# Kernel tuning notes

Measured on AMD Instinct MI355X. Metric: run time of the kernel, lower is better.

## Reference

```python
import jax, jax.numpy as jnp
from jax import lax

D_MODEL = 4096
BATCH = 1
SEQ = 16384
DEPTH = 1
DEC_BATCH = 16
DEC_SEQ = 16
PAST_LEN = 2048

CHUNK = 64
N_META = 16
HEAD_DIM = 128
D_MIX = D_MODEL
D_ATTN = D_MIX // 2
D_RNN = D_MIX - D_ATTN
N_HEADS = D_ATTN // HEAD_DIM
N_KV = N_HEADS // 4
GROUP = N_HEADS // N_KV
N_RNN_BLOCKS = 16
RNN_BLOCK = D_RNN // N_RNN_BLOCKS
RNN_CONV_W = 4
LRU_C = 8.0
D_FF = 3 * D_MODEL
FFN_CONV_W = 3
Q_BLOCK = 128
EPS = 1e-6
FORGET_BIAS = 3.0

COL_X = 0
COL_Y = COL_X + D_RNN
COL_Q = COL_Y + D_RNN
COL_K = COL_Q + D_ATTN
COL_V = COL_K + N_KV * HEAD_DIM
COL_F = COL_V + N_KV * HEAD_DIM
IN_COLS = COL_F + N_HEADS


def rms_norm(x, g):
    xf = x.astype(jnp.float32)
    y = xf * lax.rsqrt(jnp.mean(xf * xf, axis=-1, keepdims=True) + EPS) * g.astype(jnp.float32)
    return y.astype(x.dtype)


def causal_dwconv(x, buf, w, b):
    width = w.shape[0]
    T = x.shape[1]
    xp = jnp.concatenate([buf.astype(x.dtype), x], axis=1)
    out = b
    for k in range(width):
        out = out + w[k] * xp[:, k:k + T]
    return out.astype(x.dtype), xp[:, xp.shape[1] - (width - 1):]


def rg_lru(x, h0, w_a, b_a, w_x, b_x, lam):
    B, T, _ = x.shape
    xf = x.astype(jnp.float32)
    xb = xf.reshape(B, T, N_RNN_BLOCKS, RNN_BLOCK)
    r = jax.nn.sigmoid(jnp.einsum('btnc,ncd->btnd', xb, w_a.astype(jnp.float32))
                       + b_a.astype(jnp.float32).reshape(N_RNN_BLOCKS, RNN_BLOCK)).reshape(B, T, D_RNN)
    i = jax.nn.sigmoid(jnp.einsum('btnc,ncd->btnd', xb, w_x.astype(jnp.float32))
                       + b_x.astype(jnp.float32).reshape(N_RNN_BLOCKS, RNN_BLOCK)).reshape(B, T, D_RNN)
    log_a = -LRU_C * r * jax.nn.softplus(-lam.astype(jnp.float32))
    a = jnp.exp(log_a)
    bterm = jnp.sqrt(-jnp.expm1(2.0 * log_a)) * (i * xf)
    bterm = bterm.at[:, 0].add(a[:, 0] * h0.astype(jnp.float32))

    def combine(left, right):
        a1, b1 = left
        a2, b2 = right
        return a1 * a2, a2 * b1 + b2

    _, h = lax.associative_scan(combine, (a, bterm), axis=1)
    return h.astype(x.dtype), h[:, -1]


def fox_block(qg, cq, qpos, kf, ckT, vf):
    s = jnp.einsum('bqgrd,bsgd->bgrqs', qg, kf) * (HEAD_DIM ** -0.5)
    bias = cq.transpose(0, 2, 3, 1)[..., :, None] - ckT[..., None, :]
    mask = jnp.arange(kf.shape[1])[None, :] <= qpos[:, None]
    p = jax.nn.softmax(jnp.where(mask, s + bias, -jnp.inf), axis=-1)
    return jnp.einsum('bgrqs,bsgd->bqgrd', p, vf)


def fox_attention_prompt(q, k, v, logf):
    B, T = q.shape[:2]
    n_blk = -(-T // Q_BLOCK)
    pad = n_blk * Q_BLOCK - T
    c = jnp.cumsum(logf, axis=1).reshape(B, T, N_KV, GROUP)
    ckT = c.transpose(0, 2, 3, 1)
    kf = k.astype(jnp.float32)
    vf = v.astype(jnp.float32)
    qb = jnp.pad(q.astype(jnp.float32).reshape(B, T, N_KV, GROUP, HEAD_DIM),
                 ((0, 0), (0, pad), (0, 0), (0, 0), (0, 0)))
    qb = qb.reshape(B, n_blk, Q_BLOCK, N_KV, GROUP, HEAD_DIM).swapaxes(0, 1)
    cb = jnp.pad(c, ((0, 0), (0, pad), (0, 0), (0, 0))).reshape(B, n_blk, Q_BLOCK, N_KV, GROUP).swapaxes(0, 1)
    starts = jnp.arange(n_blk, dtype=jnp.int32) * Q_BLOCK

    def one(args):
        qi, ci, st = args
        return fox_block(qi, ci, st + jnp.arange(Q_BLOCK, dtype=jnp.int32), kf, ckT, vf)

    out = lax.map(one, (qb, cb, starts))
    out = out.swapaxes(0, 1).reshape(B, n_blk * Q_BLOCK, N_HEADS, HEAD_DIM)[:, :T]
    return out.astype(q.dtype)


def fox_attention_sample(q, k, v, logf, cache_k, cache_v, cache_logf):
    B, S = q.shape[:2]
    P = cache_k.shape[1]
    kf = jnp.concatenate([cache_k.astype(jnp.float32), k.astype(jnp.float32)], axis=1)
    vf = jnp.concatenate([cache_v.astype(jnp.float32), v.astype(jnp.float32)], axis=1)
    c = jnp.cumsum(jnp.concatenate([cache_logf.astype(jnp.float32), logf], axis=1), axis=1)
    c = c.reshape(B, P + S, N_KV, GROUP)
    qg = q.astype(jnp.float32).reshape(B, S, N_KV, GROUP, HEAD_DIM)
    out = fox_block(qg, c[:, P:], P + jnp.arange(S, dtype=jnp.int32), kf, c.transpose(0, 2, 3, 1), vf)
    return out.reshape(B, S, N_HEADS, HEAD_DIM).astype(q.dtype)


def layer(h, lp, cache_k, cache_v, cache_logf, h0, rnn_buf, ffn_buf):
    B, T, _ = h.shape
    u = rms_norm(h, lp['g_mix']) @ lp['w_in']
    xr = u[..., COL_X:COL_Y]
    yg = u[..., COL_Y:COL_Q]
    q = u[..., COL_Q:COL_K].reshape(B, T, N_HEADS, HEAD_DIM)
    k = u[..., COL_K:COL_V].reshape(B, T, N_KV, HEAD_DIM)
    v = u[..., COL_V:COL_F].reshape(B, T, N_KV, HEAD_DIM)
    logf = jax.nn.log_sigmoid(u[..., COL_F:].astype(jnp.float32) + lp['b_f'].astype(jnp.float32))
    xc, rnn_buf_new = causal_dwconv(xr, rnn_buf, lp['w_rnn_conv'], lp['b_rnn_conv'])
    hr, h_last = rg_lru(xc, h0, lp['w_rg_a'], lp['b_rg_a'], lp['w_rg_x'], lp['b_rg_x'], lp['lru_lambda'])
    o_rnn = hr * jax.nn.gelu(yg)
    if cache_k is None:
        o_attn = fox_attention_prompt(q, k, v, logf)
    else:
        o_attn = fox_attention_sample(q, k, v, logf, cache_k, cache_v, cache_logf)
    o = jnp.concatenate([rms_norm(o_rnn, lp['g_out_rnn']),
                         rms_norm(o_attn.reshape(B, T, D_ATTN), lp['g_out_attn'])], axis=-1)
    h = h + o @ lp['w_out']
    z = rms_norm(h, lp['g_ffn']) @ lp['w_ffn_in']
    gate, ffn_buf_new = causal_dwconv(z[..., :D_FF], ffn_buf, lp['w_ffn_conv'], lp['b_ffn_conv'])
    h = h + (jax.nn.gelu(gate) * z[..., D_FF:]) @ lp['w_ffn_out']
    return h, (k, v, logf.astype(h.dtype), h_last.astype(h.dtype), rnn_buf_new, ffn_buf_new)


def setup_inputs(seed: int = 0) -> dict:
    key = jax.random.key(seed)
    ks = iter(jax.random.split(key, 40))
    f32 = jnp.float32

    def nrm(shape, scale):
        return jax.random.normal(next(ks), shape, f32) * scale

    x_prompt = nrm((BATCH, SEQ, D_MODEL), 1.0)
    x_sample = nrm((DEC_BATCH, DEC_SEQ, D_MODEL), 1.0)
    cache_k = nrm((DEPTH, DEC_BATCH, PAST_LEN, N_KV, HEAD_DIM), 1.0)
    cache_v = nrm((DEPTH, DEC_BATCH, PAST_LEN, N_KV, HEAD_DIM), 1.0)
    cache_logf = jax.nn.log_sigmoid(FORGET_BIAS + nrm((DEPTH, DEC_BATCH, PAST_LEN, N_HEADS), 0.5))
    state_rnn_h = nrm((DEPTH, DEC_BATCH, D_RNN), 0.5)
    state_rnn_conv = nrm((DEPTH, DEC_BATCH, RNN_CONV_W - 1, D_RNN), 1.0)
    state_ffn_conv = nrm((DEPTH, DEC_BATCH, FFN_CONV_W - 1, D_FF), 1.0)
    meta_tokens = nrm((N_META, D_MODEL), 1.0)
    g_mix = 1.0 + nrm((DEPTH, D_MODEL), 0.02)
    w_in = nrm((DEPTH, D_MODEL, IN_COLS), D_MODEL ** -0.5)
    w_in = w_in.at[..., COL_F:].multiply(0.1)
    b_f = FORGET_BIAS + nrm((DEPTH, N_HEADS), 0.5)
    w_rnn_conv = nrm((DEPTH, RNN_CONV_W, D_RNN), RNN_CONV_W ** -0.5)
    b_rnn_conv = nrm((DEPTH, D_RNN), 0.01)
    w_rg_a = nrm((DEPTH, N_RNN_BLOCKS, RNN_BLOCK, RNN_BLOCK), RNN_BLOCK ** -0.5)
    b_rg_a = nrm((DEPTH, D_RNN), 0.01)
    w_rg_x = nrm((DEPTH, N_RNN_BLOCKS, RNN_BLOCK, RNN_BLOCK), RNN_BLOCK ** -0.5)
    b_rg_x = nrm((DEPTH, D_RNN), 0.01)
    a0 = jax.random.uniform(next(ks), (DEPTH, D_RNN), f32, 0.9, 0.999)
    s = a0 ** (1.0 / LRU_C)
    lru_lambda = jnp.log(s) - jnp.log1p(-s)
    g_out_rnn = 1.0 + nrm((DEPTH, D_RNN), 0.02)
    g_out_attn = 1.0 + nrm((DEPTH, D_ATTN), 0.02)
    w_out = nrm((DEPTH, D_MIX, D_MODEL), D_MIX ** -0.5)
    g_ffn = 1.0 + nrm((DEPTH, D_MODEL), 0.02)
    w_ffn_in = nrm((DEPTH, D_MODEL, 2 * D_FF), D_MODEL ** -0.5)
    w_ffn_conv = nrm((DEPTH, FFN_CONV_W, D_FF), FFN_CONV_W ** -0.5)
    b_ffn_conv = nrm((DEPTH, D_FF), 0.01)
    w_ffn_out = nrm((DEPTH, D_FF, D_MODEL), D_FF ** -0.5)
    g_final = 1.0 + nrm((D_MODEL,), 0.02)
    return {"x_prompt": x_prompt, "x_sample": x_sample, "cache_k": cache_k, "cache_v": cache_v,
            "cache_logf": cache_logf, "state_rnn_h": state_rnn_h, "state_rnn_conv": state_rnn_conv,
            "state_ffn_conv": state_ffn_conv, "meta_tokens": meta_tokens, "g_mix": g_mix, "w_in": w_in,
            "b_f": b_f, "w_rnn_conv": w_rnn_conv, "b_rnn_conv": b_rnn_conv, "w_rg_a": w_rg_a,
            "b_rg_a": b_rg_a, "w_rg_x": w_rg_x, "b_rg_x": b_rg_x, "lru_lambda": lru_lambda,
            "g_out_rnn": g_out_rnn, "g_out_attn": g_out_attn, "w_out": w_out, "g_ffn": g_ffn,
            "w_ffn_in": w_ffn_in, "w_ffn_conv": w_ffn_conv, "b_ffn_conv": b_ffn_conv,
            "w_ffn_out": w_ffn_out, "g_final": g_final}


def reference(x_prompt, x_sample, cache_k, cache_v, cache_logf, state_rnn_h, state_rnn_conv, state_ffn_conv,
              meta_tokens, g_mix, w_in, b_f, w_rnn_conv, b_rnn_conv, w_rg_a, b_rg_a, w_rg_x, b_rg_x,
              lru_lambda, g_out_rnn, g_out_attn, w_out, g_ffn, w_ffn_in, w_ffn_conv, b_ffn_conv,
              w_ffn_out, g_final):
    assert x_sample.shape[1] <= CHUNK
    B = x_prompt.shape[0]
    dt = x_prompt.dtype
    meta = jnp.broadcast_to(meta_tokens.astype(dt)[None], (B, N_META, D_MODEL))
    hp = jnp.concatenate([meta, x_prompt], axis=1)
    hs = x_sample
    new_p = []
    new_s = []
    for l in range(DEPTH):
        lp = {'g_mix': g_mix[l], 'w_in': w_in[l], 'b_f': b_f[l], 'w_rnn_conv': w_rnn_conv[l],
              'b_rnn_conv': b_rnn_conv[l], 'w_rg_a': w_rg_a[l], 'b_rg_a': b_rg_a[l], 'w_rg_x': w_rg_x[l],
              'b_rg_x': b_rg_x[l], 'lru_lambda': lru_lambda[l], 'g_out_rnn': g_out_rnn[l],
              'g_out_attn': g_out_attn[l], 'w_out': w_out[l], 'g_ffn': g_ffn[l], 'w_ffn_in': w_ffn_in[l],
              'w_ffn_conv': w_ffn_conv[l], 'b_ffn_conv': b_ffn_conv[l], 'w_ffn_out': w_ffn_out[l]}
        hp, st_p = layer(hp, lp, None, None, None,
                         jnp.zeros((B, D_RNN), jnp.float32),
                         jnp.zeros((B, RNN_CONV_W - 1, D_RNN), dt),
                         jnp.zeros((B, FFN_CONV_W - 1, D_FF), dt))
        hs, st_s = layer(hs, lp, cache_k[l], cache_v[l], cache_logf[l], state_rnn_h[l],
                         state_rnn_conv[l], state_ffn_conv[l])
        new_p.append(st_p)
        new_s.append(st_s)
    y_prompt = rms_norm(hp, g_final)[:, N_META:]
    y_sample = rms_norm(hs, g_final)
    new_k_prompt = jnp.stack([st[0] for st in new_p])
    new_v_prompt = jnp.stack([st[1] for st in new_p])
    new_logf_prompt = jnp.stack([st[2] for st in new_p])
    new_rnn_h_prompt = jnp.stack([st[3] for st in new_p])
    new_rnn_conv_prompt = jnp.stack([st[4] for st in new_p])
    new_ffn_conv_prompt = jnp.stack([st[5] for st in new_p])
    new_k_sample = jnp.stack([st[0] for st in new_s])
# ... rest of the reference not shown
```

## Files before the change

### kernel.hip

```cpp
#include <hip/hip_runtime.h>
#include <hip/hip_bf16.h>
#include <cstdio>
#include <cstdint>
#include <cmath>
constexpr int NWAVES = 8, NTHR = NWAVES * 64;
constexpr int DM = 4096, TP = 16400, ROWP = 256, MV = 16656, MP = 16896, TPP = MP - ROWP  , NSAMP = 256, PAST = 2048, SKS = 2112;
constexpr int DRNN = 2048, DFF = 12288, INC = 7184, INCP = 7424, NCH = 257  ;
constexpr float EPS = 1e-6f;

constexpr size_t O_YP = 0, O_YS = O_YP + (size_t)16384 * 4096, O_KP = O_YS + (size_t)256 * 4096, O_VP = O_KP + (size_t)TP * 512, O_LFP = O_VP + (size_t)TP * 512,
                 O_RHP = O_LFP + (size_t)TP * 16, O_RCP = O_RHP + 2048, O_FCP = O_RCP + 3 * 2048, O_KS = O_FCP + 2 * 12288, O_VS = O_KS + 256 * 512, O_LFS = O_VS + 256 * 512,
                 O_RHS = O_LFS + 256 * 16, O_RCS = O_RHS + 16 * 2048, O_FCS = O_RCS + 16 * 3 * 2048, O_END = O_FCS + 16 * 2 * 12288;

constexpr size_t MiB = 1u << 20;
constexpr size_t WS_CTL = 0, CTL_ZERO_BYTES = 64 * 1024;
constexpr size_t WS_RS1 = 1 * MiB;
constexpr size_t WS_RS2 = WS_RS1 + 128 * 1024;
constexpr size_t WS_RS3 = WS_RS2 + 256 * 1024;
constexpr size_t WS_WAT = WS_RS3 + 128 * 1024;
constexpr size_t WS_WXT = WS_WAT + 512 * 1024;
constexpr size_t WS_LF = 3 * MiB;
constexpr size_t WS_BIASP = 5 * MiB;
constexpr size_t WS_BIASS = 7 * MiB;
constexpr size_t WS_PE = 10 * MiB, WS_LE = 13 * MiB, WS_HIN = 16 * MiB;
constexpr size_t WS_SSQR = 19 * MiB, WS_SSQA = 21 * MiB;
constexpr size_t WS_SSQ2 = 23 * MiB, WS_SSQ4 = 28 * MiB;
constexpr size_t WS_W3T = 33 * MiB;
constexpr size_t WS_W4T = WS_W3T + 192 * MiB;
constexpr size_t WS_XB = WS_W4T + 96 * MiB;
constexpr size_t WS_H1 = WS_XB + 132 * MiB;
constexpr size_t WS_E = WS_H1 + 264 * MiB;
constexpr size_t WS_XR = WS_E, WS_YG = WS_XR + 66 * MiB, WS_Q = WS_YG + 66 * MiB, WS_KB = WS_Q + 66 * MiB, WS_VB = WS_KB + 33 * MiB, WS_OA = WS_VB + 33 * MiB;
constexpr size_t WS_ZG = WS_E;
constexpr size_t WS_F = WS_E + 396 * MiB;
constexpr size_t WS_W1T = WS_F, WS_W2T = WS_W1T + 58 * MiB, WS_KS = WS_W2T + 32 * MiB, WS_VS = WS_KS + 33 * MiB;
constexpr size_t WS_ZV = WS_F;
constexpr size_t WS_ACT = WS_E;
constexpr size_t WS_HEADG = WS_F, WS_HEADV = WS_F + 26 * MiB, WS_TAILG = WS_F + 52 * MiB;
constexpr size_t WS_SLAB = WS_F + 160 * MiB;
constexpr size_t WS_END = WS_F + 396 * MiB;
static_assert(WS_OA + (size_t)MP * 4096 * 2 <= WS_F && WS_VS + (size_t)16 * SKS * 512 * 2 <= WS_END && WS_VS - WS_KS == WS_VB - WS_KB && (size_t)MP * 12288 * 2 <= 396 * MiB && (size_t)INCP * 4096 * 2 <= 58 * MiB, "d_ws map");
static_assert((size_t)MP * 2048 * 2 <= 66 * MiB && (size_t)MP * 512 * 2 <= 33 * MiB && WS_SSQ4 + (size_t)MP * 64 * 4 <= WS_W3T && WS_WXT + 512 * 1024 <= WS_LF, "d_ws map 2");
constexpr int CW_BAR = 4096;
constexpr int CW_QN2S = 224, CW_KN2S = 240;
constexpr int CW_QN2 = 128, CW_KN2 = 192;
constexpr int CW_QNB = 8192, CW_DNB = 10240;
constexpr int CW_QCONV = 320;
constexpr int CW_QATT = 64;
constexpr int RING_BYTES = 147456;
constexpr int MISC_OFF = RING_BYTES;
constexpr int LDS_BYTES = RING_BYTES + 256;

namespace pg8 {
#define PG8_LAS __attribute__((address_space(3)))
typedef unsigned short bf16_t;
typedef short bf16x8 __attribute__((ext_vector_type(8)));
typedef float f32x4 __attribute__((ext_vector_type(4)));
typedef unsigned u32x4 __attribute__((ext_vector_type(4)));
constexpr int BM = 256, BK = 64, HALF = 128, HTB = HALF * BK * 2  , STAGE_BYTES = 8 * HTB, NXCD = 8, WGM = 8;

__host__ __device__ __forceinline__ int lds_byte(int r, int c) { const int st = (r >> 4) * 2 + (c >> 5), rr = r & 15, cc = c & 31, ob = rr * 64 + cc * 2; return st * 1024 + (ob ^ (((ob >> 9) & 1) << 5)); }
__host__ __device__ __forceinline__ void stage_rc(int b, int& R, int& C) { const int st = b / 1024, sb = b % 1024, swz = sb ^ (((sb >> 9) & 1) << 5); R = (st >> 1) * 16 + swz / 64; C = (st & 1) * 32 + (swz % 64) / 2; }
__host__ __device__ __forceinline__ int perm32(int rho) { const int n = rho >> 4, i = rho & 15; return 8 * (i >> 2) + 4 * n + (i & 3); }

struct Unit { int pm, pn, kt0, ntu; };
struct Gemm { const bf16_t* A; const bf16_t* Bt; int M, N, K; };

struct StaticOrder {
    int nM, nN, nwg, G, c, ntk, dup = 1; bool pack_last = false;
    __host__ __device__ void init(int M, int N, int K, int G_, int c_) { nM = M / BM; nN = N / BM; nwg = nM * nN; G = G_; c = c_; ntk = K / BK; }
    __host__ __device__ bool next(int i, Unit& u) const {
        long L = (long)i * G + c;
        if (pack_last && dup == 1 && i == nwg / G && (nwg % G)) { const int x = c & 7, k = c >> 3; if (x >= 4) return false; L = (long)i * G + (k & 15) * 8 + (k < 16 ? x : x + 4); }
        if (L >= (long)nwg * dup) return false; if (L >= nwg) L -= nwg;
        int wgid = (int)L; { const int q = nwg / NXCD, r = nwg % NXCD, xcd = wgid % NXCD, off = wgid / NXCD; wgid = (xcd < r ? xcd * (q + 1) : r * (q + 1) + (xcd - r) * q) + off; }
        const int nig = WGM * nN, gid = wgid / nig, fm = gid * WGM, gsz = (nM - fm) < WGM ? (nM - fm) : WGM;
        u.pm = fm + ((wgid % nig) % gsz); u.pn = (wgid % nig) / gsz; u.kt0 = 0; u.ntu = ntk; return true;
    }
    __device__ __forceinline__ void a_ready(const Unit&) const {}
    __device__ __forceinline__ void done(const Unit&) const {}
};
constexpr int SPLITK = 8;
struct TailOrder {
    StaticOrder full; int nN, ntk; bool panel_rounds = false;
    __host__ __device__ void init(int N, int K, int G_, int c_) { full.init(64 * BM, N, K, G_, c_); nN = N / BM; ntk = K / BK; }
    __host__ __device__ bool next(int i, Unit& u) const {
        const long L = (long)i * full.G + full.c;
        if (L < full.nwg) {
            if (panel_rounds) { const int c = full.c, vcu = (c & 7) * (full.G >> 3) + (c >> 3);
                u.pm = 1 + 16 * i + (vcu >> 4); u.pn = vcu & 15; u.kt0 = 0; u.ntu = ntk; return true; }
            full.next(i, u); u.pm += 1; return true; }
        const int s = (int)(L - full.nwg); if (s >= 2 * nN * SPLITK) return false;
        const int ks = s % SPLITK, uu = s / SPLITK; u.pn = uu % nN; u.pm = (uu / nN) ? 65 : 0; u.ntu = ntk / SPLITK; u.kt0 = ks * u.ntu; return true;
    }
    __device__ __forceinline__ void a_ready(const Unit&) const {}
    __device__ __forceinline__ void done(const Unit&) const {}
};

__device__ __forceinline__ unsigned cvt_pk_bf16(float lo, float hi) { unsigned r; asm volatile("v_cvt_pk_bf16_f32 %0, %1, %2" : "=v"(r) : "v"(lo), "v"(hi)); return r; }
typedef float f32x2 __attribute__((ext_vector_type(2)));
typedef unsigned u32x2 __attribute__((ext_vector_type(2)));
__device__ __forceinline__ u32x4 pack8(f32x4 a, f32x4 b) { u32x4 w; w.x = cvt_pk_bf16(a[0], a[1]); w.y = cvt_pk_bf16(a[2], a[3]); w.z = cvt_pk_bf16(b[0], b[1]); w.w = cvt_pk_bf16(b[2], b[3]); return w; }
__device__ __forceinline__ float log_sigmoid_f(float x) { return fminf(x, 0.f) - log1pf(__expf(-fabsf(x))); }

constexpr int G_TP = TP, G_ROWP = ROWP, G_MV = MV;

struct EpiG1 {
    static constexpr bool PERM = true, AFTER_DRAIN = false, MID = false;
    unsigned char* ws; float* out; const float* b_f;
    __device__ __forceinline__ void operator()(const f32x4 (&acc)[2][2][4][2], const Unit& u, int wr, int wc, int fr, int fq) const {
        const int pn = u.pn, pm = u.pm, row0 = pm * BM + wr * 64 + fr;
        const float* rs1 = (const float*)(ws + WS_RS1); float* LF = (float*)(ws + WS_LF);
        float *o_lfp = out + O_LFP, *o_rcp = out + O_RCP, *o_lfs = out + O_LFS, *o_rcs = out + O_RCS;
        float sc8[2][4];
#pragma unroll
        for (int ai = 0; ai < 2; ++ai)
#pragma unroll
            for (int m = 0; m < 4; ++m) sc8[ai][m] = rs1[row0 + ai * HALF + m * 16];
        if (pn < 24) {
            bf16_t* base = (bf16_t*)(ws + (pn < 8 ? WS_XR : (pn < 16 ? WS_YG : WS_Q)));
            const int col0 = (pn & 7) * BM + wc * 32 + 8 * fq;
#pragma unroll
            for (int ai = 0; ai < 2; ++ai)
#pragma unroll
                for (int m = 0; m < 4; ++m) { const int row = row0 + ai * HALF + m * 16; bf16_t* rowp = base + (size_t)row * 2048 + col0; const float s = sc8[ai][m];
#pragma unroll
                    for (int bj = 0; bj < 2; ++bj) { const f32x4 v0 = acc[ai][bj][m][0] * s, v1 = acc[ai][bj][m][1] * s; *(u32x4*)(rowp + bj * HALF) = pack8(v0, v1); }
                    if (pn < 8) {
                        float* dst = nullptr;
// ... 784 lines not shown
        if ((++sp & 255u) == 0u) { if (xb_ld(&bar[XB_TMO])) break; if (sp > XB_SPIN_CAP) { atomicAdd(&bar[XB_TMO], 1u); break; } }
    }
    nloc = mine > 0u ? mine : 1u; nx = cnt > 0u ? cnt : 1u;
}

__device__ __forceinline__ void xcd_barrier(const XcdBarrier& b) {
    asm volatile("s_waitcnt vmcnt(0)" ::: "memory");
    __syncthreads();
    if (threadIdx.x == 0) {
        unsigned* bar = b.bar;
        __builtin_amdgcn_s_waitcnt(0);
        unsigned nloc = b.st[0], nx = b.st[1];
        if (nloc == 0u) { xcd_barrier_complete(bar, b.x, nloc, nx); b.st[0] = nloc; b.st[1] = nx; }
        const unsigned old = xb_add(&bar[XB_XSUB(b.x)], 1u);
        const unsigned gen = old / nloc;
        if (old + 1u == (gen + 1u) * nloc) {
            __builtin_amdgcn_fence(__ATOMIC_RELEASE, "agent");
            asm volatile("s_waitcnt vmcnt(0)" ::: "memory");
            const unsigned og = xb_add(&bar[XB_TOP], 1u);
            const unsigned tg = og / nx;
            if (og + 1u == (tg + 1u) * nx) xb_add(&bar[XB_TOPGEN], 1u);
            else XB_SPIN(xb_ld(&bar[XB_TOPGEN]) == tg, bar);
            __builtin_amdgcn_fence(__ATOMIC_ACQUIRE, "agent");
            xb_add(&bar[XB_XGEN(b.x)], 1u);
            asm volatile("s_waitcnt vmcnt(0)" ::: "memory");
        } else {
            XB_SPIN(xb_ld(&bar[XB_XGEN(b.x)]) == gen, bar);
            __builtin_amdgcn_fence(__ATOMIC_ACQUIRE, "agent");
            asm volatile("s_waitcnt vmcnt(0)" ::: "memory");
        }
    }
    __syncthreads();
}
template <int CTRL, int ROW_MASK, int BANK_MASK> __device__ __forceinline__ float dpp_z(float v) { return __builtin_bit_cast(float, __builtin_amdgcn_update_dpp(0, __builtin_bit_cast(int, v), CTRL, ROW_MASK, BANK_MASK, false)); }
template <int NIT> __device__ __forceinline__ float wave_scan_regs(float (&x)[NIT], int lane) {
    float run = 0.f; (void)lane;
#pragma unroll
    for (int it = 0; it < NIT; ++it) { const float v0 = x[it];
        float v = v0 + dpp_z<0x111, 0xf, 0xf>(v0); v += dpp_z<0x112, 0xf, 0xf>(v0); v += dpp_z<0x113, 0xf, 0xf>(v0);
        v += dpp_z<0x114, 0xf, 0xe>(v);
        v += dpp_z<0x118, 0xf, 0xc>(v);
        v += dpp_z<0x142, 0xa, 0xf>(v);
        v += dpp_z<0x143, 0xc, 0xf>(v);
        v += run; x[it] = v; run = __builtin_bit_cast(float, __builtin_amdgcn_readlane(__builtin_bit_cast(int, v), 63)); }
    return run;
}

#ifndef G_SP2
#define G_SP2 true
#endif
#ifndef LAST_PHASE
#define LAST_PHASE 99
#endif
#ifndef PHASE_MASK
#define PHASE_MASK 0xffffu
#endif
#define PH(k) (((PHASE_MASK) >> (k)) & 1u)
#ifndef REP_MASK
#define REP_MASK 0u
#endif
#define NREP(k) (1 + (int)(((REP_MASK) >> (k)) & 1u))
typedef const __attribute__((address_space(4))) unsigned long long* kargp_t;
#define KA_BEGIN() kargp_t KA = (kargp_t)__builtin_amdgcn_kernarg_segment_ptr(); asm volatile("" : "+s"(KA)); unsigned char* const ws = (unsigned char*)(GAS unsigned char*)KA[29]; float* const out = (float*)(GAS float*)KA[28]; (void)ws; (void)out
#define IN(i) ((const float*)(const GAS float*)KA[i])
__global__ void __launch_bounds__(NTHR, 2) fwd_kernel(Args args) {
    extern __shared__ __attribute__((aligned(16))) unsigned char lds_raw[];
    LAS unsigned char* lds = (LAS unsigned char*)lds_raw;
    volatile LAS unsigned* MISC = (volatile LAS unsigned*)(lds + MISC_OFF);
    const int G = gridDim.x, bid = blockIdx.x;
    XcdBarrier bar;
    { KA_BEGIN(); (void)args;
      for (int u = threadIdx.x; u < 64; u += NTHR) MISC[u] = 0u;
      __syncthreads();
      bar = xcd_barrier_post((unsigned*)(ws + WS_CTL) + CW_BAR, MISC + 8); }
#ifndef DEFER_CONV
#define DEFER_CONV 1
#endif
constexpr int CV_I2 = 64 * 128, CV_I3 = 64 * 768, CV_I4 = 192 * 128, CV_N = CV_I2 + CV_I3 + CV_I4;
#define CONV_DECODE(t, r_) do { int r = (r_); \
        if (r < CV_I2) { const int kb = r / 128, nb = r % 128; t = TrItem{w_out, kb < 32 ? g_out_rnn : g_out_attn - 2048, W2T, 4096, 4096, 64 * kb, 32 * nb, 32 * nb}; break; } r -= CV_I2; \
        if (r < CV_I3) { const int kb = r / 768, nb = r % 768, n0 = 32 * nb, chn = n0 < DFF ? n0 : n0 - DFF; const int drow = (chn >> 7) * 256 + (n0 < DFF ? 0 : 128) + (chn & 127); \
            t = TrItem{w_ffn_in, g_ffn, W3T, 4096, 2 * DFF, 64 * kb, n0, drow}; break; } r -= CV_I3; \
        { const int kb = r / 128, nb = r % 128; t = TrItem{w_ffn_out, nullptr, W4T, DFF, 4096, 64 * kb, 32 * nb, 32 * nb}; } } while (0)
#define CONV_BATCH(more) do { if (tid == 0) MISC[2] = __hip_atomic_fetch_add(qc, 128u, __ATOMIC_RELAXED, __HIP_MEMORY_SCOPE_AGENT); \
        __syncthreads(); const int base_ = __builtin_amdgcn_readfirstlane((int)MISC[2]); __syncthreads(); \
        if (base_ >= CV_N) { more = false; break; } \
        auto get1 = [&](int j, TrItem& t) -> bool { const int r0 = base_ + wave * 16 + j; if (j >= 16 || r0 >= CV_N) return false; CONV_DECODE(t, r0); return true; }; \
        TR_RUN(get1); more = true; } while (0)
#ifndef CONV_P1_QUOTA
#define CONV_P1_QUOTA 2
#endif
#define TIDS() int tid = threadIdx.x; asm volatile("" : "+v"(tid)); const int lane = tid & 63, wave = __builtin_amdgcn_readfirstlane(tid >> 6); const int gw = bid * NWAVES + wave, NGW = G * NWAVES; (void)lane; (void)gw; (void)NGW

    for (int rep_ = 0; rep_ < NREP(0); ++rep_) { if (rep_) xcd_barrier(bar);
    if (PH(0)) { KA_BEGIN(); TIDS();
        const float *x_prompt = IN(0), *x_sample = IN(1), *cache_k = IN(2), *cache_v = IN(3), *meta_tokens = IN(8), *g_mix = IN(9), *w_in = IN(10), *w_rg_a = IN(14), *w_rg_x = IN(16),
                    *g_out_rnn = IN(19), *g_out_attn = IN(20), *w_out = IN(21), *g_ffn = IN(22), *w_ffn_in = IN(23), *w_ffn_out = IN(26);
        bf16 *WAT = (bf16*)(ws + WS_WAT), *WXT = (bf16*)(ws + WS_WXT), *W1T = (bf16*)(ws + WS_W1T), *W2T = (bf16*)(ws + WS_W2T), *W3T = (bf16*)(ws + WS_W3T), *W4T = (bf16*)(ws + WS_W4T);
        bf16 *XB = (bf16*)(ws + WS_XB), *KS = (bf16*)(ws + WS_KS), *VS = (bf16*)(ws + WS_VS); float* RS1 = (float*)(ws + WS_RS1);
        LAS float* scr = (LAS float*)(lds + wave * 16384);
        constexpr int NB1 = 225, I1 = 64 * NB1, I5 = 2 * 16 * 2 * 4, ICV = DEFER_CONV ? 0 : CV_N;
        constexpr int NITEMS = ICV + I5 + I1;
        auto get0 = [&](int j, TrItem& t) -> bool { int r = gw + j * NGW; if (r >= NITEMS) return false;
            if (r < ICV) { CONV_DECODE(t, r); return true; } r -= ICV;
            if (r < I5) { const int mat = r >> 3, rr = r & 7, kb = rr >> 2, nb = rr & 3, gate = mat >> 4, blk = mat & 15;
                t = TrItem{(gate ? w_rg_x : w_rg_a) + (size_t)blk * 16384, nullptr, (gate ? WXT : WAT) + (size_t)blk * 16384, 128, 128, 64 * kb, 32 * nb, 32 * nb}; return true; } r -= I5;
            { const int kb = r / NB1, nb = r % NB1; t = TrItem{w_in, g_mix, W1T, 4096, INC, 64 * kb, 32 * nb, 32 * nb}; } return true; };
        TR_RUN(get0);
        for (int m = gw; m < MP; m += NGW) {
            const float* src = m < 256 ? x_sample + (size_t)m * 4096 : (m < 272 ? meta_tokens + (size_t)(m - 256) * 4096 : (m < MV ? x_prompt + (size_t)(m - 272) * 4096 : nullptr));
            p0_row(src, XB + (size_t)m * 4096, RS1 + m, lane);
        }
        for (int it = gw; it < 2 * 16 * (SKS / 4); it += NGW) { const int isv = it >= 16 * (SKS / 4), r = isv ? it - 16 * (SKS / 4) : it, b = r / (SKS / 4), j0 = 4 * (r % (SKS / 4));
            if (j0 >= PAST && j0 < PAST + 16) continue;
            f32x4 a[4], c[4];
#pragma unroll
            for (int e = 0; e < 4; ++e) if (j0 < PAST) { const float* src = (isv ? cache_v : cache_k) + (size_t)(b * PAST + j0 + e) * 512 + lane * 8; a[e] = *(const GAS f32x4*)src; c[e] = *(const GAS f32x4*)(src + 4); }
#pragma unroll
            for (int e = 0; e < 4; ++e) { v4u o = (v4u){0u, 0u, 0u, 0u};
                if (j0 < PAST) { o.x = pk2(a[e].x, a[e].y); o.y = pk2(a[e].z, a[e].w); o.z = pk2(c[e].x, c[e].y); o.w = pk2(c[e].z, c[e].w); }
                *(GAS v4u*)((isv ? VS : KS) + ((size_t)b * SKS + j0 + e) * 512 + lane * 8) = o; } }
    } }
    xcd_barrier(bar);
    if (LAST_PHASE < 1) return;

    for (int rep_ = 0; rep_ < NREP(1); ++rep_) { if (rep_) xcd_barrier(bar);
    if (PH(1)) { KA_BEGIN(); const float* b_f = IN(11);
        pg8::Gemm g{(const bf16*)(ws + WS_XB), (const bf16*)(ws + WS_W1T), MP, INCP, 4096}; pg8::StaticOrder S; S.init(MP, INCP, 4096, G, bid); S.pack_last = (G == 256);
#ifdef DUP_G1
        S.dup = 2;
#endif
        pg8::EpiG1 E{ws, out, b_f};
        pg8::gemm_phase<pg8::EpiG1, pg8::StaticOrder, true, G_SP2>(lds, g, S, E);
#if DEFER_CONV
        { TIDS(); const float *g_out_rnn = IN(19), *g_out_attn = IN(20), *w_out = IN(21), *g_ffn = IN(22), *w_ffn_in = IN(23), *w_ffn_out = IN(26);
          bf16 *W2T = (bf16*)(ws + WS_W2T), *W3T = (bf16*)(ws + WS_W3T), *W4T = (bf16*)(ws + WS_W4T); LAS float* scr = (LAS float*)(lds + wave * 16384);
          unsigned* qc = (unsigned*)(ws + WS_CTL) + CW_QCONV;
          constexpr int NWG1 = (MP / 256) * (INCP / 256); const int x_ = bid & 7, k_ = bid >> 3;
          const bool idle_tail = G == 256 ? (x_ >= 4 || (NWG1 / 256) * 256 + (k_ & 15) * 8 + (k_ < 16 ? x_ : x_ + 4) >= NWG1) : ((long)((NWG1 + G - 1) / G - 1) * G + bid >= NWG1);
          if (idle_tail) { bool more = true; for (int b = 0; b < CONV_P1_QUOTA && more; ++b) CONV_BATCH(more); } }
#endif
    } }
    xcd_barrier(bar);
    if (LAST_PHASE < 2) return;

#define MAKE_RP() RnnP RP{(const bf16*)(ws + WS_XR), (const bf16*)(ws + WS_YG), (bf16*)(ws + WS_OA), (const bf16*)(ws + WS_WAT), (const bf16*)(ws + WS_WXT), IN(12), IN(13), IN(15), IN(17), IN(18), IN(5), IN(6), \
        (float*)(ws + WS_PE), (float*)(ws + WS_LE), (const float*)(ws + WS_HIN), (float*)(ws + WS_SSQR), out + O_RHP, out + O_RHS}
    for (int rep_ = 0; rep_ < NREP(2); ++rep_) { if (rep_) xcd_barrier(bar);
    if (PH(2)) { KA_BEGIN(); TIDS(); MAKE_RP();
        const float* cache_logf = IN(4); float *LF = (float*)(ws + WS_LF), *BIASP = (float*)(ws + WS_BIASP), *BIASS = (float*)(ws + WS_BIASS);
        { const float kneg = -1.0f / fox::SCALE; float xs[33];
          if (bid < 16) { const int h = bid, p0 = 2112 * wave; const float* src = LF + (size_t)ROWP * 16 + h;
#pragma unroll
              for (int it = 0; it < 33; ++it) { const int j = p0 + 64 * it + lane; xs[it] = j < TP ? src[(size_t)j * 16] : 0.f; }
              const float tot = wave_scan_regs<33>(xs, lane);
              LAS float* wt = (LAS float*)lds; if (lane == 0) wt[wave] = tot;
              __syncthreads();
              double off = 0.0;
#pragma unroll
              for (int w2 = 0; w2 < 8; ++w2) if (w2 < wave) off += (double)wt[w2];
              float* o = BIASP + (size_t)h * TPP;
#pragma unroll
              for (int it = 0; it < 33; ++it) { const int j = p0 + 64 * it + lane; if (j < TPP) o[j] = (float)(off + (double)xs[it]) * kneg; }
          } else { const int s = (bid - 16) * NWAVES + wave;
              if (s < 256) { const int b = s >> 4, h = s & 15; const float* s0 = cache_logf + (size_t)b * PAST * 16 + h; const float* s1 = LF + (size_t)(b * 16 - PAST) * 16 + h;
#pragma unroll
                  for (int it = 0; it < 33; ++it) { const int j = 64 * it + lane; xs[it] = j < PAST ? s0[(size_t)j * 16] : (j < PAST + 16 ? s1[(size_t)j * 16] : 0.f); }
                  (void)wave_scan_regs<33>(xs, lane);
                  float* o = BIASS + (size_t)s * SKS;
#pragma unroll
                  for (int it = 0; it < 33; ++it) o[64 * it + lane] = xs[it] * kneg; } } }
        { const bf16* QB = (const bf16*)(ws + WS_Q); const bf16* KB = (const bf16*)(ws + WS_KB); const bf16* KS = (const bf16*)(ws + WS_KS); unsigned* ctl = (unsigned*)(ws + WS_CTL);
          float mq[4] = {0.f, 0.f, 0.f, 0.f}, mk = 0.f, mqs[4] = {0.f, 0.f, 0.f, 0.f}, mks = 0.f;
#define SQ8(v_, s_) do { const unsigned wv_[4] = {v_.x, v_.y, v_.z, v_.w}; s_ = 0.f; _Pragma("unroll") for (int e = 0; e < 4; ++e) { const float a_ = __builtin_bit_cast(float, wv_[e] << 16), b_ = __builtin_bit_cast(float, wv_[e] & 0xffff0000u); s_ += a_ * a_ + b_ * b_; } \
            s_ = row_sum16(s_); } while (0)
          for (int c8 = gw; c8 < (MV + 7) / 8; c8 += NGW) {
              float bq[4] = {0.f, 0.f, 0.f, 0.f}, bd[4] = {0.f, 0.f, 0.f, 0.f};
              static_assert(MV % 8 == 0, "whole chunks");
#pragma unroll
              for (int t0 = 0; t0 < 8; t0 += 4) { v4u qv4[4][4], kv4[4];
#pragma unroll
                for (int u = 0; u < 4; ++u) { const int r = c8 * 8 + t0 + u; kv4[u] = *(const GAS v4u*)(KB + (size_t)r * 512 + lane * 8);
#pragma unroll
                    for (int j = 0; j < 4; ++j) qv4[u][j] = *(const GAS v4u*)(QB + (size_t)r * 2048 + (lane + 64 * j) * 8); }
#pragma unroll
                for (int u = 0; u < 4; ++u) { const int r = c8 * 8 + t0 + u; const v4u kv = kv4[u]; const v4u (&qv)[4] = qv4[u];
                  const bool smp = r < ROWP;
#pragma unroll
                  for (int j = 0; j < 4; ++j) { float s; SQ8(qv[j], s); if (smp) mqs[j] = fmaxf(mqs[j], s); else mq[j] = fmaxf(mq[j], s); bq[j] = fmaxf(bq[j], s); }
                  { float s; SQ8(kv, s); if (smp) mks = fmaxf(mks, s); else mk = fmaxf(mk, s); }
#pragma unroll
                  for (int j = 0; j < 4; ++j) { const int src = 16 * j + (lane & 15); const unsigned kw[4] = {(unsigned)__shfl((int)kv.x, src), (unsigned)__shfl((int)kv.y, src), (unsigned)__shfl((int)kv.z, src), (unsigned)__shfl((int)kv.w, src)};
                      const unsigned qw[4] = {qv[j].x, qv[j].y, qv[j].z, qv[j].w}; float d = 0.f;
#pragma unroll
                      for (int e = 0; e < 4; ++e) d += __builtin_bit_cast(float, qw[e] << 16) * __builtin_bit_cast(float, kw[e] << 16) + __builtin_bit_cast(float, qw[e] & 0xffff0000u) * __builtin_bit_cast(float, kw[e] & 0xffff0000u);
                      d = row_sum16(d);
                      bd[j] = fmaxf(bd[j], -d); } } }
              if (c8 * 8 >= ROWP && (lane & 15) == 0) { const int blk = (c8 * 8 - ROWP) >> 8;
#pragma unroll
                  for (int j = 0; j < 4; ++j) { __hip_atomic_fetch_max(ctl + CW_QNB + blk * 16 + (lane >> 4) + 4 * j, __float_as_uint(bq[j]), __ATOMIC_RELAXED, __HIP_MEMORY_SCOPE_AGENT);
                      __hip_atomic_fetch_max(ctl + CW_DNB + blk * 16 + (lane >> 4) + 4 * j, __float_as_uint(bd[j]), __ATOMIC_RELAXED, __HIP_MEMORY_SCOPE_AGENT); } } }
          for (int it0 = gw; it0 < 16 * PAST; it0 += 4 * NGW) { v4u kv4[4];
#pragma unroll
              for (int u = 0; u < 4; ++u) { const int it = it0 + u * NGW; kv4[u] = (v4u){0u, 0u, 0u, 0u};
                  if (it < 16 * PAST) { const int b = it / PAST, j = it - b * PAST; kv4[u] = *(const GAS v4u*)(KS + ((size_t)b * SKS + j) * 512 + lane * 8); } }
#pragma unroll
              for (int u = 0; u < 4; ++u) { float s; SQ8(kv4[u], s); mks = fmaxf(mks, s); } }
#undef SQ8
          if ((lane & 15) == 0) {
#pragma unroll
              for (int j = 0; j < 4; ++j) { __hip_atomic_fetch_max(ctl + CW_QN2 + (lane >> 4) + 4 * j, __float_as_uint(mq[j]), __ATOMIC_RELAXED, __HIP_MEMORY_SCOPE_AGENT);
                  __hip_atomic_fetch_max(ctl + CW_QN2S + (lane >> 4) + 4 * j, __float_as_uint(mqs[j]), __ATOMIC_RELAXED, __HIP_MEMORY_SCOPE_AGENT); }
              __hip_atomic_fetch_max(ctl + CW_KN2 + (lane >> 4), __float_as_uint(mk), __ATOMIC_RELAXED, __HIP_MEMORY_SCOPE_AGENT);
              __hip_atomic_fetch_max(ctl + CW_KN2S + (lane >> 4), __float_as_uint(mks), __ATOMIC_RELAXED, __HIP_MEMORY_SCOPE_AGENT); } }
        __syncthreads();
#ifndef DUP_RA
#define DUP_RA 1
#endif
        rnn_phase<0>(RP, lds, G, bid, NCH * 16);
    } }
// ... 33 lines not shown
                r.qk = sqrtf(__uint_as_float(ctl[CW_KN2S + g_])); } } while (0)
#if DEFER_CONV
#ifndef CONV_P3_MASK
#define CONV_P3_MASK 7
#endif
        if ((bid & CONV_P3_MASK) == 3) { bool m1 = true; while (m1) CONV_SECTION(m1); }
#endif
        unsigned* qhead = ctl + CW_QATT + 64 * rep_;
        if (tid == 0) MISC[0] = __hip_atomic_fetch_add(qhead, 2u, __ATOMIC_RELAXED, __HIP_MEMORY_SCOPE_AGENT);
        __syncthreads();
        int cur_i = __builtin_amdgcn_readfirstlane((int)MISC[0]), nxt_i = cur_i + 1;
        __syncthreads();
        if (cur_i < NITEMS) {
            fox::Seam S; fox::BRef cur, nxt; MAKE_REF(cur, cur_i);
            fox::fox_prime(ws, cur, (char*)lds_raw, S, MISC + 1);
            for (;;) {
                const bool has_next = nxt_i < NITEMS;
                unsigned nn = 0u; if (tid == 0) nn = __hip_atomic_fetch_add(qhead, 1u, __ATOMIC_RELAXED, __HIP_MEMORY_SCOPE_AGENT);
                if (has_next) MAKE_REF(nxt, nxt_i); else nxt = cur;
                fox::fox_block(ws, cur, nxt, (char*)lds_raw, S, MISC + 1);
                if (tid == 0) MISC[0] = nn;
                __syncthreads();
                const int nn_i = __builtin_amdgcn_readfirstlane((int)MISC[0]);
                __syncthreads();
                if (!has_next) break;
                cur = nxt; cur_i = nxt_i; nxt_i = nn_i;
            }
        }
#if DEFER_CONV
        { bool m2 = true; while (m2) CONV_SECTION(m2); }
#endif
    } }
    xcd_barrier(bar);
    if (LAST_PHASE < 4) return;

    for (int rep_ = 0; rep_ < NREP(4); ++rep_) { if (rep_) xcd_barrier(bar);
    if (PH(4)) { KA_BEGIN(); MAKE_RP();
        rnn_phase<1>(RP, lds, G, bid, 64 + NCH * 16);
    } }
    xcd_barrier(bar);
    { KA_BEGIN(); const float *SSQR = (const float*)(ws + WS_SSQR), *SSQA = (const float*)(ws + WS_SSQA); f32x2* RS2 = (f32x2*)(ws + WS_RS2);
    for (int m = bid * NTHR + threadIdx.x; m < MP; m += G * NTHR) { float sr = 0.f, sa = 0.f;
#pragma unroll
        for (int k = 0; k < 16; ++k) { sr += SSQR[(size_t)m * 16 + k]; sa += SSQA[(size_t)m * 16 + k]; }
        f32x2 o; if (m < MV) { const float s_r = 1.f / sqrtf(sr * (1.f / 2048.f) + EPS), s_a = 1.f / sqrtf(sa * (1.f / 2048.f) + EPS); o.x = s_r / s_a; o.y = s_a; } else { o.x = 0.f; o.y = 0.f; }
        RS2[m] = o; } }
    xcd_barrier(bar);
    if (LAST_PHASE < 5) return;

    for (int rep_ = 0; rep_ < NREP(5); ++rep_) { if (rep_) xcd_barrier(bar);
    if (PH(5)) { KA_BEGIN();
        pg8::Gemm g{(const bf16*)(ws + WS_OA), (const bf16*)(ws + WS_W2T), MP, 4096, 4096}; pg8::TailOrder S; S.init(4096, 4096, G, bid);

        pg8::EpiG2 E{ws};
        pg8::gemm_phase<pg8::EpiG2, pg8::TailOrder, true, G_SP2>(lds, g, S, E);
    } }
    xcd_barrier(bar);
    { KA_BEGIN(); TIDS(); const float* SSQ2 = (const float*)(ws + WS_SSQ2); float* RS3 = (float*)(ws + WS_RS3);
    for (int m = bid * NTHR + tid; m < MP; m += G * NTHR) {
        if (m >= 256 && m < 16640) { float s = 0.f;
#pragma unroll 16
            for (int k2 = 0; k2 < 64; ++k2) s += SSQ2[(size_t)m * 64 + k2];
            RS3[m] = 1.f / sqrtf(s * (1.f / 4096.f) + EPS); }
        else if (m >= MV) RS3[m] = 0.f; }
    { const float* SLAB = (const float*)(ws + WS_SLAB); bf16* H1B = (bf16*)(ws + WS_XB);
      for (int r = gw; r < 272; r += NGW) { const int row = r < 256 ? r : 16640 + (r - 256);
          float ss = 0.f;
#pragma unroll 4
          for (int j = 0; j < 16; ++j) { const int c = 4 * lane + 256 * j; GAS v2u* hp = (GAS v2u*)(H1B + (size_t)row * 4096 + c); const v2u xw = *hp;
              f32x4 v; v.x = __builtin_bit_cast(float, xw.x << 16); v.y = __builtin_bit_cast(float, xw.x & 0xffff0000u); v.z = __builtin_bit_cast(float, xw.y << 16); v.w = __builtin_bit_cast(float, xw.y & 0xffff0000u);
#pragma unroll
              for (int ks = 0; ks < 8; ++ks) v = v + *(const GAS f32x4*)(SLAB + ((size_t)ks * 512 + r) * 4096 + c);
              v2u w; w.x = pk2(v.x, v.y); w.y = pk2(v.z, v.w); *hp = w;
              ss += (v.x * v.x + v.y * v.y) + (v.z * v.z + v.w * v.w); }
          ss = wave_sum(ss); if (lane == 0) RS3[row] = 1.f / sqrtf(ss * (1.f / 4096.f) + EPS); } } }
    xcd_barrier(bar);
    if (LAST_PHASE < 6) return;

    for (int rep_ = 0; rep_ < NREP(6); ++rep_) { if (rep_) xcd_barrier(bar);
    if (PH(6)) { KA_BEGIN();
        pg8::Gemm g{(const bf16*)(ws + WS_XB), (const bf16*)(ws + WS_W3T), MP, 2 * DFF, 4096}; pg8::StaticOrder S; S.init(MP, 2 * DFF, 4096, G, bid);
        pg8::EpiG3F E{ws, out, IN(24), IN(25), IN(7)};
        pg8::gemm_phase<pg8::EpiG3F, pg8::StaticOrder, true, G_SP2>(lds, g, S, E);
    } }
    xcd_barrier(bar);
    if (PH(7)) { KA_BEGIN(); const float *w_ffn_conv = IN(24), *b_ffn_conv = IN(25);
        const float *HEADG = (const float*)(ws + WS_HEADG), *HEADV = (const float*)(ws + WS_HEADV), *TAILG = (const float*)(ws + WS_TAILG); bf16* ACT = (bf16*)(ws + WS_ACT);
        constexpr int NCG = DFF / 8, NG = 257;
        for (int it = bid * NTHR + threadIdx.x; it < NG * 2 * NCG; it += G * NTHR) { const int gj = it / NCG, cg = it - gj * NCG, c0 = cg * 8, g = gj >> 1, j = gj & 1;
            f32x4 t0[2], t1[2], h0[2], h1[2], vv[2], a[2];
#pragma unroll
            for (int n = 0; n < 2; ++n) { const f32x4 z = (f32x4){0.f, 0.f, 0.f, 0.f};
                t0[n] = g > 0 ? *(const GAS f32x4*)(TAILG + ((size_t)(g - 1) * 2 + 0) * DFF + c0 + 4 * n) : z; t1[n] = g > 0 ? *(const GAS f32x4*)(TAILG + ((size_t)(g - 1) * 2 + 1) * DFF + c0 + 4 * n) : z;
                h0[n] = *(const GAS f32x4*)(HEADG + ((size_t)g * 2 + 0) * DFF + c0 + 4 * n); h1[n] = *(const GAS f32x4*)(HEADG + ((size_t)g * 2 + 1) * DFF + c0 + 4 * n);
                vv[n] = *(const GAS f32x4*)(HEADV + ((size_t)g * 2 + j) * DFF + c0 + 4 * n);
                const f32x4 w0 = *(const GAS f32x4*)(w_ffn_conv + c0 + 4 * n), w1 = *(const GAS f32x4*)(w_ffn_conv + DFF + c0 + 4 * n), w2 = *(const GAS f32x4*)(w_ffn_conv + 2 * DFF + c0 + 4 * n), bb = *(const GAS f32x4*)(b_ffn_conv + c0 + 4 * n);
                const f32x4 gt = j == 0 ? bb + w0 * t0[n] + w1 * t1[n] + w2 * h0[n] : bb + w0 * t1[n] + w1 * h0[n] + w2 * h1[n];
                a[n].x = gelu_tanh(gt.x) * vv[n].x; a[n].y = gelu_tanh(gt.y) * vv[n].y; a[n].z = gelu_tanh(gt.z) * vv[n].z; a[n].w = gelu_tanh(gt.w) * vv[n].w; }
            v4u w; w.x = pk2(a[0].x, a[0].y); w.y = pk2(a[0].z, a[0].w); w.z = pk2(a[1].x, a[1].y); w.w = pk2(a[1].z, a[1].w);
            *(GAS v4u*)(ACT + (size_t)(ROWP + 64 * g + j) * DFF + c0) = w; }
    }
    xcd_barrier(bar);
    if (LAST_PHASE < 7) return;

    for (int rep_ = 0; rep_ < NREP(8); ++rep_) { if (rep_) xcd_barrier(bar);
    if (PH(8)) { KA_BEGIN();
        pg8::Gemm g{(const bf16*)(ws + WS_ACT), (const bf16*)(ws + WS_W4T), MP, 4096, DFF}; pg8::TailOrder S; S.init(4096, DFF, G, bid);
        S.panel_rounds = (G == 256);
        pg8::EpiG4 E{ws, out};
        pg8::gemm_phase<pg8::EpiG4, pg8::TailOrder, true, G_SP2>(lds, g, S, E);
    } }
    xcd_barrier(bar);
#ifdef EXTRA_BARS
    for (int eb = 0; eb < EXTRA_BARS; ++eb) xcd_barrier(bar);
#endif
    { KA_BEGIN(); TIDS(); const float* g_final = IN(27); const float* SLAB = (const float*)(ws + WS_SLAB); const bf16* H1B = (const bf16*)(ws + WS_XB);
    for (int m = MV - 1 - gw; m >= 0; m -= NGW) {
        if (m >= 256 && m < 272) continue;
        float* yrow = m < 256 ? out + O_YS + (size_t)m * 4096 : out + O_YP + (size_t)(m - 272) * 4096;
        GAS f32x4* yr = (GAS f32x4*)yrow + lane; const GAS f32x4* gf = (const GAS f32x4*)g_final + lane;
        f32x4 v[16]; float s = 0.f;
        if (m >= 256 && m < 16640) {
#pragma unroll
            for (int j = 0; j < 16; ++j) v[j] = yr[64 * j];
        } else { const int slot = m < 256 ? m : 256 + (m - 16640);
#pragma unroll
            for (int j = 0; j < 16; ++j) { const v2u hw = *((const GAS v2u*)(H1B + (size_t)m * 4096) + lane + 64 * j); f32x4 a; a.x = __builtin_bit_cast(float, hw.x << 16); a.y = __builtin_bit_cast(float, hw.x & 0xffff0000u); a.z = __builtin_bit_cast(float, hw.y << 16); a.w = __builtin_bit_cast(float, hw.y & 0xffff0000u);
#pragma unroll
                for (int ks = 0; ks < 8; ++ks) a = a + *((const GAS f32x4*)(SLAB + ((size_t)ks * 512 + slot) * 4096) + lane + 64 * j);
                v[j] = a; } }
#pragma unroll
        for (int j = 0; j < 16; ++j) s += (v[j].x * v[j].x + v[j].y * v[j].y) + (v[j].z * v[j].z + v[j].w * v[j].w);
        s = wave_sum(s);
        const float sc = 1.f / sqrtf(s * (1.f / 4096.f) + EPS);
#pragma unroll
        for (int j = 0; j < 16; ++j) { const f32x4 gg = gf[64 * j]; yr[64 * j] = v[j] * sc * gg; }
    } }
}

extern "C" void kernel_launch(void* const* d_in, const int* in_sizes, int n_in, void* d_out, int out_size, void* d_ws, size_t ws_size, hipStream_t stream) {
    static int grid = 0;
    if (grid == 0) {
        if (n_in != 28 || (size_t)out_size != O_END || ws_size < WS_END) { fprintf(stderr, "kernel_launch: built for 28 inputs, %zu outputs, >= %zu bytes of workspace; got n_in %d, out %d, ws %zu; nothing launched\n", (size_t)O_END, (size_t)WS_END, n_in, out_size, ws_size); grid = -1; return; }
        int dev = 0, cus = 0, per_cu = 0;
        if (hipGetDevice(&dev) != hipSuccess || hipDeviceGetAttribute(&cus, hipDeviceAttributeMultiprocessorCount, dev) != hipSuccess) { fprintf(stderr, "kernel_launch: hipGetDevice / hipDeviceGetAttribute failed; nothing launched\n"); grid = -1; return; }
        if (hipFuncSetAttribute((const void*)fwd_kernel, hipFuncAttributeMaxDynamicSharedMemorySize, LDS_BYTES) != hipSuccess) { fprintf(stderr, "kernel_launch: hipFuncSetAttribute failed\n"); grid = -1; return; }
        if (hipOccupancyMaxActiveBlocksPerMultiprocessor(&per_cu, (const void*)fwd_kernel, NTHR, LDS_BYTES) != hipSuccess || per_cu < 1)
            fprintf(stderr, "kernel_launch: note: the occupancy query reports %d workgroups per CU\n", per_cu);
        (void)hipGetLastError();
        grid = cus;
    }
    if (grid < 0) return;
    if (hipMemsetAsync((char*)d_ws + WS_CTL, 0, CTL_ZERO_BYTES, stream) != hipSuccess) { fprintf(stderr, "kernel_launch: hipMemsetAsync failed\n"); return; }
    Args a{};
    for (int i = 0; i < 28; ++i) a.in[i] = (const float*)d_in[i];
    a.out = (float*)d_out; a.ws = (unsigned char*)d_ws;
    hipLaunchKernelGGL(fwd_kernel, dim3(grid), dim3(NTHR), LDS_BYTES, stream, a);
    const hipError_t le = hipPeekAtLastError();
    if (le != hipSuccess) fprintf(stderr, "kernel_launch: launch failed: %s\n", hipGetErrorName(le));
}
```

Baseline: 6.765 ms.

## Move cache K/V conversion and W4 weight conversion into GEMM idle tails

Moves the bf16 conversion of the cached K/V rows out of phase 0 and into a dynamic atomic work queue that runs after the phase-1 GEMM. The conversion queue is split so that phase 1 idle tail blocks only handle the w_out and w_ffn_in transposes. The w_ffn_out (W4T) transposes move to a second queue drained by phase-6 idle tail blocks and then finished at the start of phase 7. The point is to fill the idle tail slots of the GEMM phases with otherwise serial work, at the cost of more queue atomics and a more complex cross-phase schedule.

```diff
diff --git a/kernel.hip b/kernel.hip
--- a/kernel.hip
+++ b/kernel.hip
@@ -45,6 +45,7 @@
 constexpr int CW_QN2S = 224, CW_KN2S = 240;
 constexpr int CW_QN2 = 128, CW_KN2 = 192;
 constexpr int CW_QNB = 8192, CW_DNB = 10240;
+constexpr int CW_QCONV4 = 384, CW_QCACHE = 448;
 constexpr int CW_QCONV = 320;
 constexpr int CW_QATT = 64;
 constexpr int RING_BYTES = 147456;
@@ -995,13 +996,15 @@
         if (r < CV_I3) { const int kb = r / 768, nb = r % 768, n0 = 32 * nb, chn = n0 < DFF ? n0 : n0 - DFF; const int drow = (chn >> 7) * 256 + (n0 < DFF ? 0 : 128) + (chn & 127); \
             t = TrItem{w_ffn_in, g_ffn, W3T, 4096, 2 * DFF, 64 * kb, n0, drow}; break; } r -= CV_I3; \
         { const int kb = r / 128, nb = r % 128; t = TrItem{w_ffn_out, nullptr, W4T, DFF, 4096, 64 * kb, 32 * nb, 32 * nb}; } } while (0)
-#define CONV_BATCH(more) do { if (tid == 0) MISC[2] = __hip_atomic_fetch_add(qc, 128u, __ATOMIC_RELAXED, __HIP_MEMORY_SCOPE_AGENT); \
-        __syncthreads(); const int base_ = __builtin_amdgcn_readfirstlane((int)MISC[2]); __syncthreads(); \
-        if (base_ >= CV_N) { more = false; break; } \
-        auto get1 = [&](int j, TrItem& t) -> bool { const int r0 = base_ + wave * 16 + j; if (j >= 16 || r0 >= CV_N) return false; CONV_DECODE(t, r0); return true; }; \
+#define CONV_BATCH_Q(more, qw_, lo_, hi_) do { if (tid == 0) MISC[2] = __hip_atomic_fetch_add(qw_, 128u, __ATOMIC_RELAXED, __HIP_MEMORY_SCOPE_AGENT); \
+        __syncthreads(); const int base_ = (lo_) + __builtin_amdgcn_readfirstlane((int)MISC[2]); __syncthreads(); \
+        if (base_ >= (hi_)) { more = false; break; } \
+        auto get1 = [&](int j, TrItem& t) -> bool { const int r0 = base_ + wave * 16 + j; if (j >= 16 || r0 >= (hi_)) return false; CONV_DECODE(t, r0); return true; }; \
         TR_RUN(get1); more = true; } while (0)
+constexpr int CV_A = CV_I2 + CV_I3;
+#define CONV_BATCH(more) CONV_BATCH_Q(more, qc, 0, CV_A)
 #ifndef CONV_P1_QUOTA
-#define CONV_P1_QUOTA 2
+#define CONV_P1_QUOTA 1
 #endif
 #define TIDS() int tid = threadIdx.x; asm volatile("" : "+v"(tid)); const int lane = tid & 63, wave = __builtin_amdgcn_readfirstlane(tid >> 6); const int gw = bid * NWAVES + wave, NGW = G * NWAVES; (void)lane; (void)gw; (void)NGW
 
@@ -1024,15 +1027,6 @@
             const float* src = m < 256 ? x_sample + (size_t)m * 4096 : (m < 272 ? meta_tokens + (size_t)(m - 256) * 4096 : (m < MV ? x_prompt + (size_t)(m - 272) * 4096 : nullptr));
             p0_row(src, XB + (size_t)m * 4096, RS1 + m, lane);
         }
-        for (int it = gw; it < 2 * 16 * (SKS / 4); it += NGW) { const int isv = it >= 16 * (SKS / 4), r = isv ? it - 16 * (SKS / 4) : it, b = r / (SKS / 4), j0 = 4 * (r % (SKS / 4));
-            if (j0 >= PAST && j0 < PAST + 16) continue;
-            f32x4 a[4], c[4];
-#pragma unroll
-            for (int e = 0; e < 4; ++e) if (j0 < PAST) { const float* src = (isv ? cache_v : cache_k) + (size_t)(b * PAST + j0 + e) * 512 + lane * 8; a[e] = *(const GAS f32x4*)src; c[e] = *(const GAS f32x4*)(src + 4); }
-#pragma unroll
-            for (int e = 0; e < 4; ++e) { v4u o = (v4u){0u, 0u, 0u, 0u};
-                if (j0 < PAST) { o.x = pk2(a[e].x, a[e].y); o.y = pk2(a[e].z, a[e].w); o.z = pk2(c[e].x, c[e].y); o.w = pk2(c[e].z, c[e].w); }
-                *(GAS v4u*)((isv ? VS : KS) + ((size_t)b * SKS + j0 + e) * 512 + lane * 8) = o; } }
     } }
     xcd_barrier(bar);
     if (LAST_PHASE < 1) return;
@@ -1046,9 +1040,25 @@
         pg8::EpiG1 E{ws, out, b_f};
         pg8::gemm_phase<pg8::EpiG1, pg8::StaticOrder, true, G_SP2>(lds, g, S, E);
 #if DEFER_CONV
-        { TIDS(); const float *g_out_rnn = IN(19), *g_out_attn = IN(20), *w_out = IN(21), *g_ffn = IN(22), *w_ffn_in = IN(23), *w_ffn_out = IN(26);
-          bf16 *W2T = (bf16*)(ws + WS_W2T), *W3T = (bf16*)(ws + WS_W3T), *W4T = (bf16*)(ws + WS_W4T); LAS float* scr = (LAS float*)(lds + wave * 16384);
-          unsigned* qc = (unsigned*)(ws + WS_CTL) + CW_QCONV;
+        { TIDS(); const float *cache_k = IN(2), *cache_v = IN(3), *g_out_rnn = IN(19), *g_out_attn = IN(20), *w_out = IN(21), *g_ffn = IN(22), *w_ffn_in = IN(23), *w_ffn_out = IN(26);
+          bf16 *W2T = (bf16*)(ws + WS_W2T), *W3T = (bf16*)(ws + WS_W3T), *W4T = (bf16*)(ws + WS_W4T), *KS = (bf16*)(ws + WS_KS), *VS = (bf16*)(ws + WS_VS); LAS float* scr = (LAS float*)(lds + wave * 16384);
+          unsigned* qc = (unsigned*)(ws + WS_CTL) + CW_QCONV; unsigned* qk = (unsigned*)(ws + WS_CTL) + CW_QCACHE;
+          { constexpr int NCI = 2 * 16 * (SKS / 4);
+            for (;;) { if (tid == 0) MISC[2] = __hip_atomic_fetch_add(qk, 128u, __ATOMIC_RELAXED, __HIP_MEMORY_SCOPE_AGENT);
+                __syncthreads(); const int cbase = __builtin_amdgcn_readfirstlane((int)MISC[2]); __syncthreads();
+                if (cbase >= NCI) break;
+                for (int u = 0; u < 16; u += 2) { f32x4 a[2][4], c[2][4]; int isv[2], b[2], j0[2]; bool ok[2];
+#pragma unroll
+                    for (int w2 = 0; w2 < 2; ++w2) { const int it = cbase + wave * 16 + u + w2; ok[w2] = it < NCI; isv[w2] = it >= 16 * (SKS / 4); const int r = isv[w2] ? it - 16 * (SKS / 4) : it; b[w2] = r / (SKS / 4); j0[w2] = 4 * (r % (SKS / 4));
+                        if (j0[w2] >= PAST && j0[w2] < PAST + 16) ok[w2] = false;
+#pragma unroll
+                        for (int e = 0; e < 4; ++e) if (ok[w2] && j0[w2] < PAST) { const float* src = (isv[w2] ? cache_v : cache_k) + (size_t)(b[w2] * PAST + j0[w2] + e) * 512 + lane * 8; a[w2][e] = *(const GAS f32x4*)src; c[w2][e] = *(const GAS f32x4*)(src + 4); } }
+#pragma unroll
+                    for (int w2 = 0; w2 < 2; ++w2) if (ok[w2]) {
+#pragma unroll
+                        for (int e = 0; e < 4; ++e) { v4u o = (v4u){0u, 0u, 0u, 0u};
+                            if (j0[w2] < PAST) { o.x = pk2(a[w2][e].x, a[w2][e].y); o.y = pk2(a[w2][e].z, a[w2][e].w); o.z = pk2(c[w2][e].x, c[w2][e].y); o.w = pk2(c[w2][e].z, c[w2][e].w); }
+                            *(GAS v4u*)((isv[w2] ? VS : KS) + ((size_t)b[w2] * SKS + j0[w2] + e) * 512 + lane * 8) = o; } } } } }
           constexpr int NWG1 = (MP / 256) * (INCP / 256); const int x_ = bid & 7, k_ = bid >> 3;
           const bool idle_tail = G == 256 ? (x_ >= 4 || (NWG1 / 256) * 256 + (k_ & 15) * 8 + (k_ < 16 ? x_ : x_ + 4) >= NWG1) : ((long)((NWG1 + G - 1) / G - 1) * G + bid >= NWG1);
           if (idle_tail) { bool more = true; for (int b = 0; b < CONV_P1_QUOTA && more; ++b) CONV_BATCH(more); } }
@@ -1248,9 +1258,21 @@
         pg8::Gemm g{(const bf16*)(ws + WS_XB), (const bf16*)(ws + WS_W3T), MP, 2 * DFF, 4096}; pg8::StaticOrder S; S.init(MP, 2 * DFF, 4096, G, bid);
         pg8::EpiG3F E{ws, out, IN(24), IN(25), IN(7)};
         pg8::gemm_phase<pg8::EpiG3F, pg8::StaticOrder, true, G_SP2>(lds, g, S, E);
+#if DEFER_CONV
+        { TIDS(); const float *g_out_rnn = IN(19), *g_out_attn = IN(20), *w_out = IN(21), *g_ffn = IN(22), *w_ffn_in = IN(23), *w_ffn_out = IN(26);
+          bf16 *W2T = (bf16*)(ws + WS_W2T), *W3T = (bf16*)(ws + WS_W3T), *W4T = (bf16*)(ws + WS_W4T); LAS float* scr = (LAS float*)(lds + wave * 16384);
+          unsigned* qc4 = (unsigned*)(ws + WS_CTL) + CW_QCONV4;
+          constexpr int NWG3 = (MP / 256) * (2 * DFF / 256); const bool idle3 = (long)((NWG3 + G - 1) / G - 1) * G + bid >= NWG3;
+          if (idle3) { bool more = true; for (int b = 0; b < 3 && more; ++b) CONV_BATCH_Q(more, qc4, CV_A, CV_N); } }
+#endif
     } }
     xcd_barrier(bar);
     if (PH(7)) { KA_BEGIN(); const float *w_ffn_conv = IN(24), *b_ffn_conv = IN(25);
+#if DEFER_CONV
+        { TIDS(); const float *g_out_rnn = IN(19), *g_out_attn = IN(20), *w_out = IN(21), *g_ffn = IN(22), *w_ffn_in = IN(23), *w_ffn_out = IN(26);
+          bf16 *W2T = (bf16*)(ws + WS_W2T), *W3T = (bf16*)(ws + WS_W3T), *W4T = (bf16*)(ws + WS_W4T); LAS float* scr = (LAS float*)(lds + wave * 16384);
+          unsigned* qc4 = (unsigned*)(ws + WS_CTL) + CW_QCONV4; bool m4 = true; while (m4) CONV_BATCH_Q(m4, qc4, CV_A, CV_N); }
+#endif
         const float *HEADG = (const float*)(ws + WS_HEADG), *HEADV = (const float*)(ws + WS_HEADV), *TAILG = (const float*)(ws + WS_TAILG); bf16* ACT = (bf16*)(ws + WS_ACT);
         constexpr int NCG = DFF / 8, NG = 257;
         for (int it = bid * NTHR + threadIdx.x; it < NG * 2 * NCG; it += G * NTHR) { const int gj = it / NCG, cg = it - gj * NCG, c0 = cg * 8, g = gj >> 1, j = gj & 1;
```

Result: no change. 6.696 ms (-1.0%).
